# Optimization experiments

Measured on AMD Instinct MI355X. Metric: run time of the kernel, lower is better.

The kernel has to match this reference:

```python
"""Two layers of a chunk-causal hybrid streaming encoder (parallel short-conv + multi-head latent attention mixers, Griffin-style gated merge, sandwich RMSNorm, SwiGLU FFN), run for two request groups with shared weights.

Inputs:
  x_prompt    (BATCH, SEQ, D_MODEL)          first SEQ frames of BATCH new streams (positions 0..SEQ-1)
  x_sample    (DEC_BATCH, DEC_SEQ, D_MODEL)  next DEC_SEQ frames of DEC_BATCH running streams (positions PAST_LEN..)
  state_conv  (DEPTH, DEC_BATCH, CONV_W-1, D_CONV)   last 2 rows of the gated conv input u = C * (W_in x)
  cache_ckv   (DEPTH, DEC_BATCH, PAST_LEN, KV_LORA)  normalised MLA compressed KV latent of the past frames
  cache_krope (DEPTH, DEC_BATCH, PAST_LEN, QK_ROPE)  decoupled rotary key (rotated) of the past frames
  weights stacked along a leading DEPTH axis.
Outputs (tuple):
  y_prompt           (BATCH, SEQ, D_MODEL)
  y_sample           (DEC_BATCH, DEC_SEQ, D_MODEL)
  new_conv_prompt    (DEPTH, BATCH, CONV_W-1, D_CONV)
  new_ckv_prompt     (DEPTH, BATCH, SEQ, KV_LORA)
  new_krope_prompt   (DEPTH, BATCH, SEQ, QK_ROPE)
  new_conv_sample    (DEPTH, DEC_BATCH, CONV_W-1, D_CONV)
  new_ckv_sample     (DEPTH, DEC_BATCH, DEC_SEQ, KV_LORA)
  new_krope_sample   (DEPTH, DEC_BATCH, DEC_SEQ, QK_ROPE)
"""
import jax, jax.numpy as jnp
from jax import lax

D_MODEL = 1024
BATCH = 16
SEQ = 2048
DEPTH = 2
DEC_BATCH = 8
DEC_SEQ = 32
PAST_LEN = 2048

CHUNK = 64
D_CONV = 1024
CONV_W = 3
N_HEADS = 16
QK_NOPE = 64
QK_ROPE = 32
V_HEAD = 64
Q_LORA = 384
KV_LORA = 256
D_FF = 2816
ROPE_THETA = 10000.0
EPS = 1e-6
Q_BLOCK = 128
ATTN_SCALE = (QK_NOPE + QK_ROPE) ** -0.5
NEG_INF = -1e30
D_IN = 3 * D_CONV + Q_LORA + KV_LORA + QK_ROPE + 2 * D_MODEL


def rmsnorm(x, g):
    xf = x.astype(jnp.float32)
    y = xf * lax.rsqrt(jnp.mean(xf * xf, axis=-1, keepdims=True) + EPS)
    return (y * g.astype(jnp.float32)).astype(x.dtype)


def apply_rope(x, pos):
    half = QK_ROPE // 2
    inv = ROPE_THETA ** (-jnp.arange(half, dtype=jnp.float32) / half)
    ang = pos.astype(jnp.float32)[:, None] * inv[None, :]
    cos = jnp.cos(ang)[None, :, None, :]
    sin = jnp.sin(ang)[None, :, None, :]
    xf = x.astype(jnp.float32)
    x1, x2 = xf[..., :half], xf[..., half:]
    return jnp.concatenate([x1 * cos - x2 * sin, x1 * sin + x2 * cos], axis=-1).astype(x.dtype)


def attend_block(q_nope, q_rope, q_pos, k_nope, k_rope, v, k_pos):
    s = (jnp.einsum('bqhn,bkhn->bhqk', q_nope, k_nope)
         + jnp.einsum('bqhr,bkr->bhqk', q_rope, k_rope))
    s = s.astype(jnp.float32) * ATTN_SCALE
    mask = (k_pos // CHUNK)[None, :] <= (q_pos // CHUNK)[:, None]
    s = jnp.where(mask[None, None], s, jnp.float32(NEG_INF))
    p = jax.nn.softmax(s, axis=-1).astype(v.dtype)
    return jnp.einsum('bhqk,bkhv->bqhv', p, v)


def mixer(h, pos, conv_hist, ckv_past, krope_past, k_pos, w_in, norm_q, norm_kv,
          w_uq, w_ukv, conv_w, w_conv_out, w_attn_out, w_merge):
    bsz, s_len, _ = h.shape
    proj = h @ w_in
    o1, o2, o3 = D_CONV, 2 * D_CONV, 3 * D_CONV
    o4 = o3 + Q_LORA
    o5 = o4 + KV_LORA
    o6 = o5 + QK_ROPE
    o7 = o6 + D_MODEL
    b_g, c_g, xin, q_lat, ckv, k_r, g_a, g_b = jnp.split(proj, [o1, o2, o3, o4, o5, o6, o7], axis=-1)

    u = c_g * xin
    u_ext = jnp.concatenate([conv_hist, u], axis=1)
    conv = (conv_w[0] * u_ext[:, 0:s_len] + conv_w[1] * u_ext[:, 1:s_len + 1]
            + conv_w[2] * u_ext[:, 2:s_len + 2])
    y_a = (b_g * conv) @ w_conv_out
    new_conv = u_ext[:, -(CONV_W - 1):]

    q = (rmsnorm(q_lat, norm_q) @ w_uq).reshape(bsz, s_len, N_HEADS, QK_NOPE + QK_ROPE)
    q_nope, q_rope = q[..., :QK_NOPE], apply_rope(q[..., QK_NOPE:], pos)
    c_new = rmsnorm(ckv, norm_kv)
    kr_new = apply_rope(k_r[:, :, None, :], pos)[:, :, 0]
    if ckv_past is None:
        c_all, kr_all = c_new, kr_new
    else:
        c_all = jnp.concatenate([ckv_past, c_new], axis=1)
        kr_all = jnp.concatenate([krope_past, kr_new], axis=1)
    n_keys = c_all.shape[1]
    kv = (c_all @ w_ukv).reshape(bsz, n_keys, N_HEADS, QK_NOPE + V_HEAD)
    k_nope, v = kv[..., :QK_NOPE], kv[..., QK_NOPE:]
    if ckv_past is None:
        n_blk = s_len // Q_BLOCK
        qn_b = jnp.moveaxis(q_nope.reshape(bsz, n_blk, Q_BLOCK, N_HEADS, QK_NOPE), 1, 0)
        qr_b = jnp.moveaxis(q_rope.reshape(bsz, n_blk, Q_BLOCK, N_HEADS, QK_ROPE), 1, 0)
        pos_b = pos.reshape(n_blk, Q_BLOCK)
        out = lax.map(lambda a: attend_block(a[0], a[1], a[2], k_nope, kr_all, v, k_pos),
                      (qn_b, qr_b, pos_b))
        attn = jnp.moveaxis(out, 0, 1).reshape(bsz, s_len, N_HEADS * V_HEAD)
    else:
        attn = attend_block(q_nope, q_rope, pos, k_nope, kr_all, v, k_pos).reshape(bsz, s_len, N_HEADS * V_HEAD)
    y_b = attn @ w_attn_out

    mixed = (jax.nn.sigmoid(g_a) * y_a + jax.nn.sigmoid(g_b) * y_b) @ w_merge
    return mixed, new_conv, c_new, kr_new


def layer(x, pos, k_pos, conv_hist, ckv_past, krope_past, w_in, norm_attn_pre, norm_attn_post,
          norm_q, norm_kv, w_uq, w_ukv, conv_w, w_conv_out, w_attn_out, w_merge,
          norm_ffn_pre, norm_ffn_post, w_gate_up, w_down):
    m, new_conv, c_new, kr_new = mixer(rmsnorm(x, norm_attn_pre), pos, conv_hist, ckv_past, krope_past,
                                       k_pos, w_in, norm_q, norm_kv, w_uq, w_ukv, conv_w,
                                       w_conv_out, w_attn_out, w_merge)
    x = x + rmsnorm(m, norm_attn_post)
    gu = rmsnorm(x, norm_ffn_pre) @ w_gate_up
    f = (jax.nn.silu(gu[..., :D_FF]) * gu[..., D_FF:]) @ w_down
    x = x + rmsnorm(f, norm_ffn_post)
    return x, new_conv, c_new, kr_new


def setup_inputs(seed: int = 0) -> dict:
    key = jax.random.key(seed)
    ks = jax.random.split(key, 24)
    f32 = jnp.float32

    def nrm(k, shape, scale):
        return jax.random.normal(k, shape, f32) * scale

    def gain(k, n):
        return 1.0 + 0.05 * jax.random.normal(k, (DEPTH, n), f32)

    return {
        "x_prompt": nrm(ks[0], (BATCH, SEQ, D_MODEL), 1.0),
        "x_sample": nrm(ks[1], (DEC_BATCH, DEC_SEQ, D_MODEL), 1.0),
        "state_conv": nrm(ks[2], (DEPTH, DEC_BATCH, CONV_W - 1, D_CONV), 1.0),
        "cache_ckv": nrm(ks[3], (DEPTH, DEC_BATCH, PAST_LEN, KV_LORA), 1.0),
        "cache_krope": nrm(ks[4], (DEPTH, DEC_BATCH, PAST_LEN, QK_ROPE), 1.0),
        "w_in": nrm(ks[5], (DEPTH, D_MODEL, D_IN), D_MODEL ** -0.5),
        "norm_attn_pre": gain(ks[6], D_MODEL),
        "norm_attn_post": gain(ks[7], D_MODEL),
        "norm_q": gain(ks[8], Q_LORA),
        "norm_kv": gain(ks[9], KV_LORA),
        "w_uq": nrm(ks[10], (DEPTH, Q_LORA, N_HEADS * (QK_NOPE + QK_ROPE)), Q_LORA ** -0.5),
        "w_ukv": nrm(ks[11], (DEPTH, KV_LORA, N_HEADS * (QK_NOPE + V_HEAD)), KV_LORA ** -0.5),
        "conv_w": nrm(ks[12], (DEPTH, CONV_W, D_CONV), CONV_W ** -0.5),
        "w_conv_out": nrm(ks[13], (DEPTH, D_CONV, D_MODEL), D_CONV ** -0.5),
        "w_attn_out": nrm(ks[14], (DEPTH, N_HEADS * V_HEAD, D_MODEL), (N_HEADS * V_HEAD) ** -0.5),
        "w_merge": nrm(ks[15], (DEPTH, D_MODEL, D_MODEL), D_MODEL ** -0.5),
        "norm_ffn_pre": gain(ks[16], D_MODEL),
        "norm_ffn_post": gain(ks[17], D_MODEL),
        "w_gate_up": nrm(ks[18], (DEPTH, D_MODEL, 2 * D_FF), D_MODEL ** -0.5),
        "w_down": nrm(ks[19], (DEPTH, D_FF, D_MODEL), D_FF ** -0.5),
    }


def reference(x_prompt, x_sample, state_conv, cache_ckv, cache_krope, w_in, norm_attn_pre,
              norm_attn_post, norm_q, norm_kv, w_uq, w_ukv, conv_w, w_conv_out, w_attn_out,
              w_merge, norm_ffn_pre, norm_ffn_post, w_gate_up, w_down):
    s_p = x_prompt.shape[1]
    s_s = x_sample.shape[1]
    past = cache_ckv.shape[2]
    pos_p = jnp.arange(s_p, dtype=jnp.int32)
    pos_s = past + jnp.arange(s_s, dtype=jnp.int32)
    kpos_s = jnp.arange(past + s_s, dtype=jnp.int32)
    hist_p = jnp.zeros((x_prompt.shape[0], CONV_W - 1, D_CONV), x_prompt.dtype)

    xp, xs = x_prompt, x_sample
    conv_p, ckv_p, kr_p, conv_s, ckv_s, kr_s = [], [], [], [], [], []
    for l in range(DEPTH):
        w = (w_in[l], norm_attn_pre[l], norm_attn_post[l], norm_q[l], norm_kv[l], w_uq[l], w_ukv[l],
             conv_w[l], w_conv_out[l], w_attn_out[l], w_merge[l], norm_ffn_pre[l], norm_ffn_post[l],
             w_gate_up[l], w_down[l])
        xp, nc, cn, kn = layer(xp, pos_p, pos_p, hist_p, None, None, *w)
        conv_p.append(nc); ckv_p.append(cn); kr_p.append(kn)
        xs, nc, cn, kn = layer(xs, pos_s, kpos_s, state_conv[l], cache_ckv[l], cache_krope[l], *w)
        conv_s.append(nc); ckv_s.append(cn); kr_s.append(kn)

    return (xp, xs, jnp.stack(conv_p), jnp.stack(ckv_p), jnp.stack(kr_p),
            jnp.stack(conv_s), jnp.stack(ckv_s), jnp.stack(kr_s))
```

## Files before the change

### kernel.hip

```cpp
#include <hip/hip_runtime.h>
#include <hip/hip_cooperative_groups.h>
#include <cstdio>
#include <cstdint>
namespace cg = cooperative_groups;
constexpr int NWAVES = 8;
constexpr int D = 1024, TP = 32768, TS = 256, T = TP + TS, SEQ = 2048, NB = 16, DB = 8, DSEQ = 32, PAST = 2048, SKEYS = PAST + DSEQ, KT = TP + DB * SKEYS;
constexpr int DIN = 5792, DINP = 5888, QL = 384, KVL = 256, RP = 32, DFF = 2816, NH = 16, LATP = 768;
constexpr int G0_ROWS = 16384, G1_ROWS = T - G0_ROWS, G1_KEYS = KT - G0_ROWS, VT_LD = 33024;
constexpr float EPS = 1e-6f;
constexpr float QSCALE = 0.10206207261596577f * 1.4426950408889634f;
static_assert(T % 256 == 0 && G1_ROWS % 256 == 0 && G1_KEYS % 256 == 0 && KT % 256 == 0 && G1_KEYS == VT_LD, "tiles");
constexpr size_t O_Y = 0, O_CONV_P = (size_t)T * D, O_CKV_P = O_CONV_P + 2 * NB * 2 * D, O_KR_P = O_CKV_P + (size_t)2 * TP * KVL, O_CONV_S = O_KR_P + (size_t)2 * TP * RP,
                 O_CKV_S = O_CONV_S + 2 * DB * 2 * D, O_KR_S = O_CKV_S + (size_t)2 * TS * KVL, O_END = O_KR_S + (size_t)2 * TS * RP;
static_assert(O_END == 52936704, "d_out size");
constexpr size_t MiB = 1u << 20, U1 = (size_t)T * D * 2;
constexpr size_t WS_RSA = 256 * 1024, WS_RSB = 512 * 1024;
constexpr size_t WS_ROPE = 1 * MiB, WS_W = 2 * MiB, WS_R0 = 40 * MiB, WS_R1 = WS_R0 + U1, WS_R2 = WS_R1 + U1, WS_R3 = WS_R2 + U1, WS_R6 = WS_R3 + 178 * MiB;
constexpr size_t WS_QLN = WS_R6, WS_CALL = WS_QLN + (size_t)T * QL * 2, WS_KR = WS_CALL + (size_t)KT * KVL * 2, WS_END = WS_KR + (size_t)KT * RP * 2;
constexpr size_t W_IN = 0, W_UQ = W_IN + (size_t)DINP * D, W_UK = W_UQ + (size_t)1536 * QL, W_UV = W_UK + (size_t)1024 * KVL, W_CONV = W_UV + (size_t)1024 * KVL,
                 W_ATTN = W_CONV + (size_t)D * D, W_MERGE = W_ATTN + (size_t)D * D, W_GU = W_MERGE + (size_t)D * D, W_DOWN = W_GU + (size_t)2 * DFF * D, W_END = W_DOWN + (size_t)D * DFF;
static_assert(WS_W + W_END * 2 <= WS_R0, "weights fit");
constexpr size_t WS_BG = WS_R3, WS_U = WS_R3 + U1, WS_LAT = WS_R3 + 2 * U1;
constexpr size_t WS_QN = WS_R3, WS_QR = WS_QN + (size_t)G1_ROWS * 1024 * 2, WS_KN = WS_QR + (size_t)G1_ROWS * 512 * 2, WS_VT = WS_KN + (size_t)G1_KEYS * 1024 * 2, WS_GEND = WS_VT + (size_t)1024 * VT_LD * 2;
static_assert(WS_GEND <= WS_R6 && WS_LAT + (size_t)T * LATP * 2 <= WS_R6 && WS_R3 + (size_t)T * DFF * 2 <= WS_R6, "R3 region");
// ... 420 lines not shown
      for (int i = blockIdx.x * 512 + F.tid; i < DB * PAST * KVL / 8; i += F.G * 512) { const int e = i * 8, b = e / (PAST * KVL), r = e % (PAST * KVL);
          const f32x4 a = *(const f32x4*)(cc + e), c = *(const f32x4*)(cc + e + 4);
          *(u32x4*)(Call + (size_t)(TP + b * SKEYS) * KVL + r) = (u32x4){pk2(a[0], a[1]), pk2(a[2], a[3]), pk2(c[0], c[1]), pk2(c[2], c[3])}; }
      for (int i = blockIdx.x * 512 + F.tid; i < DB * PAST * RP / 8; i += F.G * 512) { const int e = i * 8, b = e / (PAST * RP), r = e % (PAST * RP);
          const f32x4 a = *(const f32x4*)(ck + e), c = *(const f32x4*)(ck + e + 4);
          *(u32x4*)(KR + (size_t)(TP + b * SKEYS) * RP + r) = (u32x4){pk2(a[0], a[1]), pk2(a[2], a[3]), pk2(c[0], c[1]), pk2(c[2], c[3])}; } }
    float cw0[16], cw1[16], cw2[16];
    ld16f(cw0, F.in[12] + (size_t)l * 3 * D + 16 * lane); ld16f(cw1, F.in[12] + (size_t)l * 3 * D + D + 16 * lane); ld16f(cw2, F.in[12] + (size_t)l * 3 * D + 2 * D + 16 * lane);
    float gq[8], gk[8];
#pragma unroll
    for (int i = 0; i < 8; ++i) { gq[i] = lane < 48 ? F.in[8][l * QL + 8 * lane + i] : 0.f; gk[i] = lane < 32 ? F.in[9][l * KVL + 8 * lane + i] : 0.f; }
    const int gw = blockIdx.x * NWAVES + F.wave, NGW = F.G * NWAVES;
    for (int run = gw; run < T / 8; run += NGW) {
        const int t0 = run * 8; const bool smp = t0 >= TP;
        const int b = smp ? (t0 - TP) / DSEQ : t0 / SEQ, s0 = smp ? (t0 - TP) % DSEQ : t0 % SEQ, slen = smp ? DSEQ : SEQ;
        float up1[16], up2[16];
        if (s0 == 0) {
            if (smp) { const float* hs = F.in[2] + ((size_t)(l * DB + b) * 2) * D + 16 * lane; ld16f(up2, hs); ld16f(up1, hs + D); }
            else {
#pragma unroll
                for (int i = 0; i < 16; ++i) { up1[i] = 0.f; up2[i] = 0.f; } }
        } else { ld16bf(up1, U + (size_t)(t0 - 1) * D + 16 * lane); ld16bf(up2, U + (size_t)(t0 - 2) * D + 16 * lane); }
#pragma unroll 1
        for (int i4 = 0; i4 < 8; i4 += 2) {
            u32x4 rU[2][2], rB[2][2], rQ[2], rC[2]; unsigned rR1[2], rR2[2];
#pragma unroll
            for (int q = 0; q < 2; ++q) { const int t = t0 + i4 + q; const bf16_t* lat = LAT + (size_t)t * LATP;
                rU[q][0] = *(const u32x4*)(U + (size_t)t * D + 16 * lane); rU[q][1] = *(const u32x4*)(U + (size_t)t * D + 16 * lane + 8);
                rB[q][0] = *(const u32x4*)(Bg + (size_t)t * D + 16 * lane); rB[q][1] = *(const u32x4*)(Bg + (size_t)t * D + 16 * lane + 8);
                rQ[q] = (u32x4){0u, 0u, 0u, 0u}; rC[q] = rQ[q]; rR1[q] = 0u; rR2[q] = 0u;
                if (lane < 48) rQ[q] = *(const u32x4*)(lat + 8 * lane);
                if (lane < 32) rC[q] = *(const u32x4*)(lat + QL + 8 * lane);
                if (lane < 16) { rR1[q] = lat[QL + KVL + lane]; rR2[q] = lat[QL + KVL + 16 + lane]; } }
#pragma unroll
            for (int q = 0; q < 2; ++q) {
            const int t = t0 + i4 + q, s = s0 + i4 + q;
            float uc[16], bg[16], y[16];
            cvt16(uc, rU[q][0], rU[q][1]); cvt16(bg, rB[q][0], rB[q][1]);
#pragma unroll
            for (int i = 0; i < 16; ++i) y[i] = bg[i] * (cw0[i] * up2[i] + cw1[i] * up1[i] + cw2[i] * uc[i]);
            *(u32x4*)(YAin + (size_t)t * D + 16 * lane) = (u32x4){pk2(y[0], y[1]), pk2(y[2], y[3]), pk2(y[4], y[5]), pk2(y[6], y[7])};
            *(u32x4*)(YAin + (size_t)t * D + 16 * lane + 8) = (u32x4){pk2(y[8], y[9]), pk2(y[10], y[11]), pk2(y[12], y[13]), pk2(y[14], y[15])};
            if (s >= slen - 2) {
                float* oc = smp ? F.out + O_CONV_S + ((size_t)(l * DB + b) * 2 + (s - (slen - 2))) * D : F.out + O_CONV_P + ((size_t)(l * NB + b) * 2 + (s - (slen - 2))) * D;
#pragma unroll
                for (int j = 0; j < 4; ++j) *(f32x4*)(oc + 16 * lane + 4 * j) = (f32x4){uc[4 * j], uc[4 * j + 1], uc[4 * j + 2], uc[4 * j + 3]};
            }
#pragma unroll
            for (int i = 0; i < 16; ++i) { up2[i] = up1[i]; up1[i] = uc[i]; }
            const size_t krow = smp ? (size_t)(TP + b * SKEYS + PAST + s) : (size_t)t;
            const int pos = smp ? PAST + s : s;
            { float v[8]; const u32x4 w = rQ[q];
              v[0] = bflo(w.x); v[1] = bfhi(w.x); v[2] = bflo(w.y); v[3] = bfhi(w.y); v[4] = bflo(w.z); v[5] = bfhi(w.z); v[6] = bflo(w.w); v[7] = bfhi(w.w);
              float ss = 0.f;
#pragma unroll
              for (int i = 0; i < 8; ++i) ss += v[i] * v[i];
              const float r = rsqrtf(wave_sum(ss) * (1.f / QL) + EPS);
              if (lane < 48) *(u32x4*)(QLn + (size_t)t * QL + 8 * lane) = (u32x4){pk2(v[0] * r * gq[0], v[1] * r * gq[1]), pk2(v[2] * r * gq[2], v[3] * r * gq[3]), pk2(v[4] * r * gq[4], v[5] * r * gq[5]), pk2(v[6] * r * gq[6], v[7] * r * gq[7])}; }
            { float v[8]; const u32x4 w = rC[q];
              v[0] = bflo(w.x); v[1] = bfhi(w.x); v[2] = bflo(w.y); v[3] = bfhi(w.y); v[4] = bflo(w.z); v[5] = bfhi(w.z); v[6] = bflo(w.w); v[7] = bfhi(w.w);
              float ss = 0.f;
#pragma unroll
              for (int i = 0; i < 8; ++i) ss += v[i] * v[i];
              const float r = rsqrtf(wave_sum(ss) * (1.f / KVL) + EPS);
              if (lane < 32) {
#pragma unroll
                  for (int i = 0; i < 8; ++i) v[i] = v[i] * r * gk[i];
                  float* oc = smp ? F.out + O_CKV_S + ((size_t)l * TS + (t - TP)) * KVL : F.out + O_CKV_P + ((size_t)l * TP + t) * KVL;
                  *(f32x4*)(oc + 8 * lane) = (f32x4){v[0], v[1], v[2], v[3]}; *(f32x4*)(oc + 8 * lane + 4) = (f32x4){v[4], v[5], v[6], v[7]};
                  *(u32x4*)(Call + krow * KVL + 8 * lane) = (u32x4){pk2(v[0], v[1]), pk2(v[2], v[3]), pk2(v[4], v[5]), pk2(v[6], v[7])}; } }
            if (lane < 16) { const float x1 = __uint_as_float(rR1[q] << 16), x2 = __uint_as_float(rR2[q] << 16); const float c = rope[pos * 32 + lane], sn = rope[pos * 32 + 16 + lane];
                const float o1 = x1 * c - x2 * sn, o2 = x1 * sn + x2 * c;
                float* ok = smp ? F.out + O_KR_S + ((size_t)l * TS + (t - TP)) * RP : F.out + O_KR_P + ((size_t)l * TP + t) * RP;
                ok[lane] = o1; ok[16 + lane] = o2;
                KR[krow * RP + lane] = (bf16_t)(pk2(o1, o1) & 0xffffu); KR[krow * RP + 16 + lane] = (bf16_t)(pk2(o2, o2) & 0xffffu); }
            }
        }
    }
}
namespace att {
constexpr int KP = 208, VP = 144, KB = 64 * KP, VB = 64 * VP, BUFB = KB + VB;
struct Ptrs { const bf16_t *Qn, *Qr, *Kn, *Vt, *KR; bf16_t* ATT; const float* rope; };
__device__ __forceinline__ float fmax3(float a, float b, float c) { return fmaxf(fmaxf(a, b), c); }
__device__ __forceinline__ void tile_core(const bf16x8 (&kf)[2][6], const bf16x8 (&vf)[2][4], const bf16x8 (&qf)[6], float& m, float& l, f32x16 (&o)[2], int nvalid, int hi) {
    f32x16 p0, p1;
#pragma unroll
    for (int r = 0; r < 16; ++r) { p0[r] = 0.f; p1[r] = 0.f; }
#pragma unroll
    for (int d0 = 0; d0 < 6; ++d0) { p0 = __builtin_amdgcn_mfma_f32_32x32x16_bf16(kf[0][d0], qf[d0], p0, 0, 0, 0); p1 = __builtin_amdgcn_mfma_f32_32x32x16_bf16(kf[1][d0], qf[d0], p1, 0, 0, 0); }
    if (nvalid < 64) {
#pragma unroll
        for (int r = 0; r < 16; ++r) { const int kv = (r & 3) + 8 * (r >> 2) + 4 * hi; if (kv >= nvalid) p0[r] = -1e30f; if (kv + 32 >= nvalid) p1[r] = -1e30f; }
    }
    float rm = fmax3(p0[0], p0[1], p1[0]);
#pragma unroll
    for (int r = 1; r < 16; ++r) rm = fmax3(rm, p0[r], p1[r]);
    rm = fmaxf(rm, __shfl_xor(rm, 32));
    if (__any(rm > m)) { const float mn = fmaxf(m, rm), f = __builtin_amdgcn_exp2f(m - mn); l *= f; m = mn;
#pragma unroll
        for (int r = 0; r < 16; ++r) { o[0][r] *= f; o[1][r] *= f; } }
    float s = 0.f;
#pragma unroll
    for (int r = 0; r < 16; ++r) { p0[r] = __builtin_amdgcn_exp2f(p0[r] - m); p1[r] = __builtin_amdgcn_exp2f(p1[r] - m); s += p0[r] + p1[r]; }
    l += s;
    bf16x8 pa[4];
    { u32x4 w;
      w = (u32x4){pk2(p0[0], p0[1]), pk2(p0[2], p0[3]), pk2(p0[4], p0[5]), pk2(p0[6], p0[7])}; pa[0] = __builtin_bit_cast(bf16x8, w);
      w = (u32x4){pk2(p0[8], p0[9]), pk2(p0[10], p0[11]), pk2(p0[12], p0[13]), pk2(p0[14], p0[15])}; pa[1] = __builtin_bit_cast(bf16x8, w);
      w = (u32x4){pk2(p1[0], p1[1]), pk2(p1[2], p1[3]), pk2(p1[4], p1[5]), pk2(p1[6], p1[7])}; pa[2] = __builtin_bit_cast(bf16x8, w);
      w = (u32x4){pk2(p1[8], p1[9]), pk2(p1[10], p1[11]), pk2(p1[12], p1[13]), pk2(p1[14], p1[15])}; pa[3] = __builtin_bit_cast(bf16x8, w); }
#pragma unroll
    for (int db = 0; db < 2; ++db)
#pragma unroll
        for (int s4 = 0; s4 < 4; ++s4) o[db] = __builtin_amdgcn_mfma_f32_32x32x16_bf16(vf[db][s4], pa[s4], o[db], 0, 0, 0);
}
__device__ __forceinline__ void load_q(bf16x8 (&qf)[6], const bf16_t* qn, const bf16_t* qr, const float* rp, int hi) {
#pragma unroll
    for (int d0 = 0; d0 < 4; ++d0) qf[d0] = *(const bf16x8*)(qn + d0 * 16 + hi * 8);
    const u32x4 a = *(const u32x4*)(qr + hi * 8), b = *(const u32x4*)(qr + 16 + hi * 8);
    const f32x4 c0 = *(const f32x4*)(rp + hi * 8), c1 = *(const f32x4*)(rp + hi * 8 + 4), s0 = *(const f32x4*)(rp + 16 + hi * 8), s1 = *(const f32x4*)(rp + 16 + hi * 8 + 4);
    const float x1[8] = {bflo(a.x), bfhi(a.x), bflo(a.y), bfhi(a.y), bflo(a.z), bfhi(a.z), bflo(a.w), bfhi(a.w)};
    const float x2[8] = {bflo(b.x), bfhi(b.x), bflo(b.y), bfhi(b.y), bflo(b.z), bfhi(b.z), bflo(b.w), bfhi(b.w)};
    const float cs[8] = {c0[0], c0[1], c0[2], c0[3], c1[0], c1[1], c1[2], c1[3]}, sn[8] = {s0[0], s0[1], s0[2], s0[3], s1[0], s1[1], s1[2], s1[3]};
    float o1[8], o2[8];
#pragma unroll
    for (int j = 0; j < 8; ++j) { o1[j] = x1[j] * cs[j] - x2[j] * sn[j]; o2[j] = x1[j] * sn[j] + x2[j] * cs[j]; }
    u32x4 w1 = (u32x4){pk2(o1[0], o1[1]), pk2(o1[2], o1[3]), pk2(o1[4], o1[5]), pk2(o1[6], o1[7])}, w2 = (u32x4){pk2(o2[0], o2[1]), pk2(o2[2], o2[3]), pk2(o2[4], o2[5]), pk2(o2[6], o2[7])};
    qf[4] = __builtin_bit_cast(bf16x8, w1); qf[5] = __builtin_bit_cast(bf16x8, w2);
}
__device__ __forceinline__ void prompt_unit(LAS unsigned char* lds, const Ptrs& P, int qloc0, int qglob0, int kloc0, int kglob0, int h, int qb) {
    int tid_ = threadIdx.x; asm volatile("" : "+v"(tid_));
    const int tid = tid_, lane = tid & 63, r32 = lane & 31, hi = lane >> 5; const int wid = __builtin_amdgcn_readfirstlane(tid >> 6);
    const int NTL = 4 * qb + 4, cq = 4 * qb + (wid >> 1);
    bf16x8 qf[6];
    { const int ql = qloc0 + 32 * wid + r32, pos = qb * 256 + 32 * wid + r32;
      load_q(qf, P.Qn + (size_t)ql * 1024 + h * 64, P.Qr + (size_t)ql * 512 + h * 32, P.rope + pos * 32, hi); }
    const bf16_t* kn_src = P.Kn + (size_t)(kloc0 + (tid >> 3)) * 1024 + h * 64 + (tid & 7) * 8;
    const bf16_t* vt_src = P.Vt + (size_t)(h * 64 + (tid >> 3)) * VT_LD + kloc0 + (tid & 7) * 8;
    const bf16_t* kr_src = P.KR + (size_t)(kglob0 + ((tid & 255) >> 2)) * 32 + (tid & 3) * 8;
    const int k_w = (tid >> 3) * KP + (tid & 7) * 16, r_w = ((tid & 255) >> 2) * KP + 128 + (tid & 3) * 16;
    const int v_w = KB + (tid >> 3) * VP + ((tid & 7) >> 1) * 32 + (tid & 1) * 8;
    u32x4 kreg, vreg, rreg = (u32x4){0u, 0u, 0u, 0u};
    kreg = *(const u32x4*)kn_src; vreg = *(const u32x4*)vt_src; if (tid < 256) rreg = *(const u32x4*)kr_src;
    *(LAS u32x4*)(lds + k_w) = kreg; if (tid < 256) *(LAS u32x4*)(lds + r_w) = rreg;
    *(LAS u32x2*)(lds + v_w) = (u32x2){vreg.x, vreg.y}; *(LAS u32x2*)(lds + v_w + 16) = (u32x2){vreg.z, vreg.w};
    __syncthreads();
    float m = -1e30f, l = 0.f; f32x16 o[2];
#pragma unroll
    for (int r = 0; r < 16; ++r) { o[0][r] = 0.f; o[1][r] = 0.f; }
    for (int j = 0; j < NTL; ++j) {
        const bool more = j + 1 < NTL;
        if (more) { kreg = *(const u32x4*)(kn_src + (size_t)(j + 1) * 64 * 1024); vreg = *(const u32x4*)(vt_src + (j + 1) * 64); if (tid < 256) rreg = *(const u32x4*)(kr_src + (size_t)(j + 1) * 64 * 32); }
        if (j <= cq) {
            const LAS unsigned char* buf = lds + (j & 1) * BUFB;
            bf16x8 kf[2][6], vf[2][4];
#pragma unroll
            for (int kb = 0; kb < 2; ++kb)
#pragma unroll
                for (int d0 = 0; d0 < 6; ++d0) kf[kb][d0] = *(const LAS bf16x8*)(buf + (kb * 32 + r32) * KP + d0 * 32 + hi * 16);
#pragma unroll
            for (int db = 0; db < 2; ++db)
#pragma unroll
                for (int s4 = 0; s4 < 4; ++s4) vf[db][s4] = *(const LAS bf16x8*)(buf + KB + (db * 32 + r32) * VP + s4 * 32 + hi * 16);
            tile_core(kf, vf, qf, m, l, o, 64, hi);
        }
        if (more) { LAS unsigned char* nb = lds + ((j + 1) & 1) * BUFB;
            *(LAS u32x4*)(nb + k_w) = kreg; if (tid < 256) *(LAS u32x4*)(nb + r_w) = rreg;
            *(LAS u32x2*)(nb + v_w) = (u32x2){vreg.x, vreg.y}; *(LAS u32x2*)(nb + v_w + 16) = (u32x2){vreg.z, vreg.w}; }
        __syncthreads();
    }
    l += __shfl_xor(l, 32);
    const float inv = 1.0f / l;
    bf16_t* orow = P.ATT + (size_t)(qglob0 + 32 * wid + r32) * 1024 + h * 64;
#pragma unroll
    for (int db = 0; db < 2; ++db)
#pragma unroll
        for (int g = 0; g < 4; ++g) { u32x2 w; w.x = pk2(o[db][4 * g] * inv, o[db][4 * g + 1] * inv); w.y = pk2(o[db][4 * g + 2] * inv, o[db][4 * g + 3] * inv);
            *(u32x2*)(orow + 32 * db + 8 * g + 4 * hi) = w; }
}
__device__ __forceinline__ void sample_unit(LAS unsigned char* lds, const Ptrs& P, int b, int h) {
    int tid_ = threadIdx.x; asm volatile("" : "+v"(tid_));
    const int tid = tid_, lane = tid & 63, r32 = lane & 31, hi = lane >> 5; const int wid = __builtin_amdgcn_readfirstlane(tid >> 6);
    const int qglob0 = TP + b * DSEQ, qloc0 = qglob0 - G0_ROWS, kglob0 = TP + b * SKEYS, kloc0 = kglob0 - G0_ROWS;
    bf16x8 qf[6];
    load_q(qf, P.Qn + (size_t)(qloc0 + r32) * 1024 + h * 64, P.Qr + (size_t)(qloc0 + r32) * 512 + h * 32, P.rope + (PAST + r32) * 32, hi);
    float m = -1e30f, l = 0.f; f32x16 o[2];
#pragma unroll
    for (int r = 0; r < 16; ++r) { o[0][r] = 0.f; o[1][r] = 0.f; }
    constexpr int NTS = (SKEYS + 63) / 64;
    for (int j = wid; j < NTS; j += NWAVES) {
        const int nvalid = (SKEYS - j * 64) < 64 ? (SKEYS - j * 64) : 64;
        bf16x8 kf[2][6], vf[2][4];
#pragma unroll
        for (int kb = 0; kb < 2; ++kb) { int key = j * 64 + kb * 32 + r32; key = key < SKEYS ? key : SKEYS - 1;
            const bf16_t* kn = P.Kn + (size_t)(kloc0 + key) * 1024 + h * 64 + hi * 8; const bf16_t* kr = P.KR + (size_t)(kglob0 + key) * 32 + hi * 8;
#pragma unroll
            for (int d0 = 0; d0 < 4; ++d0) kf[kb][d0] = *(const bf16x8*)(kn + d0 * 16);
            kf[kb][4] = *(const bf16x8*)(kr); kf[kb][5] = *(const bf16x8*)(kr + 16); }
#pragma unroll
        for (int db = 0; db < 2; ++db) { const bf16_t* vr = P.Vt + (size_t)(h * 64 + db * 32 + r32) * VT_LD + kloc0 + j * 64 + 4 * hi;
#pragma unroll
            for (int s4 = 0; s4 < 4; ++s4) { u32x2 a = (u32x2){0u, 0u}, c = (u32x2){0u, 0u};
                if (16 * s4 + 4 * hi < nvalid) a = *(const u32x2*)(vr + 16 * s4); if (16 * s4 + 8 + 4 * hi < nvalid) c = *(const u32x2*)(vr + 16 * s4 + 8);
                const u32x4 w = (u32x4){a.x, a.y, c.x, c.y}; vf[db][s4] = __builtin_bit_cast(bf16x8, w); } }
        tile_core(kf, vf, qf, m, l, o, nvalid, hi);
    }
    l += __shfl_xor(l, 32);
    LAS float* OL = (LAS float*)lds + wid * (32 * 68); LAS float* ML = (LAS float*)(lds + NWAVES * 32 * 68 * 4);
#pragma unroll
    for (int db = 0; db < 2; ++db)
#pragma unroll
        for (int g = 0; g < 4; ++g) *(LAS f32x4*)(OL + r32 * 68 + 32 * db + 8 * g + 4 * hi) = (f32x4){o[db][4 * g], o[db][4 * g + 1], o[db][4 * g + 2], o[db][4 * g + 3]};
    if (hi == 0) { ML[wid * 64 + r32] = m; ML[wid * 64 + 32 + r32] = l; }
    __syncthreads();
    { const int q = tid >> 4, d = (tid & 15) * 4; float M = -1e30f;
#pragma unroll
      for (int w = 0; w < NWAVES; ++w) M = fmaxf(M, ML[w * 64 + q]);
      float L = 0.f; f32x4 acc = (f32x4){0.f, 0.f, 0.f, 0.f};
#pragma unroll
      for (int w = 0; w < NWAVES; ++w) { const float f = __builtin_amdgcn_exp2f(ML[w * 64 + q] - M); L += f * ML[w * 64 + 32 + q]; acc = acc + *(const LAS f32x4*)((LAS float*)lds + w * (32 * 68) + q * 68 + d) * f; }
      const float inv = 1.0f / L; u32x2 wv; wv.x = pk2(acc[0] * inv, acc[1] * inv); wv.y = pk2(acc[2] * inv, acc[3] * inv);
      *(u32x2*)(P.ATT + (size_t)(qglob0 + q) * 1024 + h * 64 + d) = wv; }
    __syncthreads();
}
__device__ __forceinline__ void attn_phase(LAS unsigned char* lds, const Ptrs& P, int g, int G) {
    const int vb = (G % 8 == 0) ? (int)((blockIdx.x & 7) * (G >> 3) + (blockIdx.x >> 3)) : (int)blockIdx.x;
    for (int pi = vb; pi < 512; pi += G) { const int combo = pi >> 2, s = pi & 3, bl = combo >> 4, h = combo & 15;
        const int brow_glob = (g * 8 + bl) * SEQ, brow_loc = brow_glob - g * G0_ROWS;
#pragma unroll 1
        for (int hf = 0; hf < 2; ++hf) { const int qb = hf ? 7 - s : s; prompt_unit(lds, P, brow_loc + qb * 256, brow_glob + qb * 256, brow_loc, brow_glob, h, qb); } }
    if (g == 1) for (int ui = blockIdx.x; ui < DB * NH; ui += G) sample_unit(lds, P, ui >> 4, ui & 15);
}
}
#define XB_TMO      128
#define XB_XCNT(j)  (256  + 64 * (j))
#define XB_XSUB(j)  (1280 + 64 * (j))
#define XB_XGEN(j)  (2304 + 64 * (j))
#define XB_TOP      3328
#define XB_TOPGEN   3392
#define XCD_BAR_WORDS 3456
#define XB_SPIN_CAP (1u << 18)

__device__ __forceinline__ unsigned xb_ld(unsigned* p)              { return __hip_atomic_load(p, __ATOMIC_RELAXED, __HIP_MEMORY_SCOPE_AGENT); }
__device__ __forceinline__ unsigned xb_add(unsigned* p, unsigned v) { return __hip_atomic_fetch_add(p, v, __ATOMIC_RELAXED, __HIP_MEMORY_SCOPE_AGENT); }
__device__ __forceinline__ unsigned xb_xcc_id() { return (unsigned)__builtin_amdgcn_s_getreg((3 << 11) | 20) & 0xFu; }
#define XB_SPIN(cond, bar) do { unsigned _sp = 0; while (cond) { __builtin_amdgcn_s_sleep(1); \
    if ((++_sp & 255u) == 0u) { if (xb_ld(&(bar)[XB_TMO])) break; if (_sp > XB_SPIN_CAP) { atomicAdd(&(bar)[XB_TMO], 1u); break; } } } } while (0)

struct XcdBarrier {
    unsigned* bar; unsigned x;
    volatile __attribute__((address_space(3))) unsigned* st;
};

__device__ __forceinline__ XcdBarrier xcd_barrier_post(unsigned* bar, volatile __attribute__((address_space(3))) unsigned* st) {
    XcdBarrier b; b.bar = bar; b.x = xb_xcc_id(); b.st = st;
    if (threadIdx.x == 0) (void)xb_add(&bar[XB_XCNT(b.x)], 1u);
    return b;
}
__device__ __forceinline__ void xcd_barrier_complete(unsigned* bar, unsigned x, unsigned& nloc, unsigned& nx) {
    const unsigned G = gridDim.x * gridDim.y * gridDim.z;
    unsigned sum, cnt, mine, sp = 0u;
    for (;;) {
        sum = 0u; cnt = 0u; mine = 0u;
#pragma unroll
        for (unsigned j = 0; j < 16; ++j) { const unsigned c = xb_ld(&bar[XB_XCNT(j)]); sum += c; cnt += (c > 0u) ? 1u : 0u; mine = (j == x) ? c : mine; }
        if (sum == G) break;
        __builtin_amdgcn_s_sleep(1);
        if ((++sp & 255u) == 0u) { if (xb_ld(&bar[XB_TMO])) break; if (sp > XB_SPIN_CAP) { atomicAdd(&bar[XB_TMO], 1u); break; } }
    }
    nloc = mine > 0u ? mine : 1u; nx = cnt > 0u ? cnt : 1u;
}

__device__ __forceinline__ void xcd_barrier(const XcdBarrier& b) {
    asm volatile("s_waitcnt vmcnt(0)" ::: "memory");
    __syncthreads();
    if (threadIdx.x == 0) {
        unsigned* bar = b.bar;
        __builtin_amdgcn_s_waitcnt(0);
        unsigned nloc = b.st[0], nx = b.st[1];
        if (nloc == 0u) { xcd_barrier_complete(bar, b.x, nloc, nx); b.st[0] = nloc; b.st[1] = nx; }
        const unsigned old = xb_add(&bar[XB_XSUB(b.x)], 1u);
        const unsigned gen = old / nloc;
        if (old + 1u == (gen + 1u) * nloc) {
            __builtin_amdgcn_fence(__ATOMIC_RELEASE, "agent");
            asm volatile("s_waitcnt vmcnt(0)" ::: "memory");
            const unsigned og = xb_add(&bar[XB_TOP], 1u);
            const unsigned tg = og / nx;
            if (og + 1u == (tg + 1u) * nx) xb_add(&bar[XB_TOPGEN], 1u);
            else XB_SPIN(xb_ld(&bar[XB_TOPGEN]) == tg, bar);
            __builtin_amdgcn_fence(__ATOMIC_ACQUIRE, "agent");
            xb_add(&bar[XB_XGEN(b.x)], 1u);
            asm volatile("s_waitcnt vmcnt(0)" ::: "memory");
        } else {
            XB_SPIN(xb_ld(&bar[XB_XGEN(b.x)]) == gen, bar);
            __builtin_amdgcn_fence(__ATOMIC_ACQUIRE, "agent");
            asm volatile("s_waitcnt vmcnt(0)" ::: "memory");
        }
    }
    __syncthreads();
}

__device__ __forceinline__ void small_gemm(LAS unsigned char* lds, unsigned char* ws, size_t oA, size_t oB, int N_out, int K, int kind, size_t oO, int ldc, int G) {
    int tid_ = threadIdx.x; asm volatile("" : "+v"(tid_));
    const int tid = tid_, lane = tid & 63, r32 = lane & 31, hi = lane >> 5; const int wid = __builtin_amdgcn_readfirstlane(tid >> 6);
    const int kq = wid & 3, rh = wid >> 2;
    const bool paired = kind == pg8::EK_SWIGLU;
    const int nitems = 4 * (N_out / 64);
    const bf16_t* A = (const bf16_t*)(ws + oA) + (size_t)TP * K; const bf16_t* Bt = (const bf16_t*)(ws + oB);
    const int kslice = K / 4, k0 = kq * kslice;
    LAS float* PA = (LAS float*)lds; LAS float* PB = (LAS float*)(lds + 65536);
    for (int it = blockIdx.x; it < nitems; it += G) {
        const int rb = it & 3, cg = it >> 2;
        int browa, ocol;
        if (paired) { const int tile = cg >> 1, half = cg & 1; browa = tile * 256 + half * 64; ocol = tile * 128 + half * 64; } else { browa = cg * 64; ocol = cg * 64; }
        const bf16_t* ap = A + (size_t)(rb * 64 + rh * 32 + r32) * K + k0 + 8 * hi;
        const bf16_t* bp0 = Bt + (size_t)(browa + r32) * K + k0 + 8 * hi;
        f32x16 ca[2], cb[2];
#pragma unroll
        for (int r = 0; r < 16; ++r) { ca[0][r] = 0.f; ca[1][r] = 0.f; cb[0][r] = 0.f; cb[1][r] = 0.f; }
        if (paired) {
#pragma unroll 2
            for (int k = 0; k < kslice; k += 16) {
                const bf16x8 af = *(const bf16x8*)(ap + k);
                const bf16x8 b0 = *(const bf16x8*)(bp0 + k), b1 = *(const bf16x8*)(bp0 + (size_t)32 * K + k), b2 = *(const bf16x8*)(bp0 + (size_t)128 * K + k), b3 = *(const bf16x8*)(bp0 + (size_t)160 * K + k);
                ca[0] = __builtin_amdgcn_mfma_f32_32x32x16_bf16(af, b0, ca[0], 0, 0, 0); ca[1] = __builtin_amdgcn_mfma_f32_32x32x16_bf16(af, b1, ca[1], 0, 0, 0);
                cb[0] = __builtin_amdgcn_mfma_f32_32x32x16_bf16(af, b2, cb[0], 0, 0, 0); cb[1] = __builtin_amdgcn_mfma_f32_32x32x16_bf16(af, b3, cb[1], 0, 0, 0);
            }
        } else {
#pragma unroll 4
            for (int k = 0; k < kslice; k += 16) {
                const bf16x8 af = *(const bf16x8*)(ap + k);
                const bf16x8 b0 = *(const bf16x8*)(bp0 + k), b1 = *(const bf16x8*)(bp0 + (size_t)32 * K + k);
                ca[0] = __builtin_amdgcn_mfma_f32_32x32x16_bf16(af, b0, ca[0], 0, 0, 0); ca[1] = __builtin_amdgcn_mfma_f32_32x32x16_bf16(af, b1, ca[1], 0, 0, 0);
            }
        }
#pragma unroll
        for (int nb = 0; nb < 2; ++nb)
#pragma unroll
            for (int r = 0; r < 16; ++r) { PA[((kq * 4 + rh * 2 + nb) * 16 + r) * 64 + lane] = ca[nb][r]; if (paired) PB[((kq * 4 + rh * 2 + nb) * 16 + r) * 64 + lane] = cb[nb][r]; }
        __syncthreads();
        { const int blk = tid >> 7, r = (tid >> 3) & 15, h2 = (tid >> 2) & 1, g = tid & 3;
          f32x4 v0 = (f32x4){0.f, 0.f, 0.f, 0.f}, v1 = v0, w0 = v0, w1 = v0;
#pragma unroll
          for (int q = 0; q < 4; ++q) { const int o = ((q * 4 + blk) * 16 + r) * 64 + h2 * 32 + 8 * g;
              v0 = v0 + *(const LAS f32x4*)(PA + o); v1 = v1 + *(const LAS f32x4*)(PA + o + 4);
              if (paired) { w0 = w0 + *(const LAS f32x4*)(PB + o); w1 = w1 + *(const LAS f32x4*)(PB + o + 4); } }
          const int orow = TP + rb * 64 + (blk >> 1) * 32 + (r & 3) + 8 * (r >> 2) + 4 * h2, c = ocol + (blk & 1) * 32 + 8 * g;
          const size_t off = (size_t)orow * ldc + c; bf16_t* O = (bf16_t*)(ws + oO);
          if (kind == pg8::EK_SWIGLU) {
              { const float rr = ((const float*)(ws + WS_RSB))[orow]; v0 = v0 * rr; v1 = v1 * rr; w0 = w0 * rr; w1 = w1 * rr; }
#pragma unroll
              for (int i = 0; i < 4; ++i) { v0[i] = v0[i] * pg8::sigm(v0[i]) * w0[i]; v1[i] = v1[i] * pg8::sigm(v1[i]) * w1[i]; }
          } else if (kind == pg8::EK_GATE) { const u32x4 gg = *(const u32x4*)((const bf16_t*)(ws + WS_R1) + off);
              v0[0] *= bflo(gg.x); v0[1] *= bfhi(gg.x); v0[2] *= bflo(gg.y); v0[3] *= bfhi(gg.y); v1[0] *= bflo(gg.z); v1[1] *= bfhi(gg.z); v1[2] *= bflo(gg.w); v1[3] *= bfhi(gg.w);
          } else if (kind == pg8::EK_COMBINE) { const u32x4 y = *(const u32x4*)((const bf16_t*)(ws + WS_R1) + off); const u32x4 gg = *(const u32x4*)((const bf16_t*)(ws + WS_R2) + off);
              v0[0] = bflo(y.x) + bflo(gg.x) * v0[0]; v0[1] = bfhi(y.x) + bfhi(gg.x) * v0[1]; v0[2] = bflo(y.y) + bflo(gg.y) * v0[2]; v0[3] = bfhi(y.y) + bfhi(gg.y) * v0[3];
              v1[0] = bflo(y.z) + bflo(gg.z) * v1[0]; v1[1] = bfhi(y.z) + bfhi(gg.z) * v1[1]; v1[2] = bflo(y.w) + bflo(gg.w) * v1[2]; v1[3] = bfhi(y.w) + bfhi(gg.w) * v1[3]; }
          *(u32x4*)(O + off) = (u32x4){pk2(v0[0], v0[1]), pk2(v0[2], v0[3]), pk2(v1[0], v1[1]), pk2(v1[2], v1[3])}; }
        __syncthreads();
    }
}

constexpr int NSTEP = 18;
__host__ __device__ constexpr bool step_sync(int l, int s) { return !(s == 3 || s == 4 || s == 5 || s == 8 || s == 9 || (s == 0 && l != 0)); }
__device__ __forceinline__ void run_gemm(Frame& F, int s) {
    unsigned char* ws = F.ws;
    const int grp = (s >= 8) ? 1 : 0;
    size_t oA = WS_R0, oB = WS_W, oO = WS_R1;
    int M = T, N = D, K = D, kind = pg8::EK_PLAIN, ldc = 1024, rot = 0; float scale = 1.f;
    if (s == 1) { oB = WS_W + W_IN * 2; N = DINP; kind = pg8::EK_WIN; oO = WS_BG; }
    else if (s == 3) { oB = WS_W + W_CONV * 2; kind = pg8::EK_GATE; oO = WS_R1; }
    else if (s == 4 || s == 8) { oA = WS_QLN + (size_t)grp * G0_ROWS * QL * 2; oB = WS_W + W_UQ * 2; M = grp ? G1_ROWS : G0_ROWS; N = 1536; K = QL; kind = pg8::EK_Q; oO = WS_QN; scale = QSCALE; rot = grp ? 0 : 128; }
    else if (s == 5 || s == 9) { oA = WS_CALL + (size_t)grp * G0_ROWS * KVL * 2; oB = WS_W + W_UK * 2; M = grp ? G1_KEYS : G0_ROWS; N = 1024; K = KVL; oO = WS_KN; rot = grp ? 112 : 0; }
    else if (s == 6 || s == 10) { oA = WS_W + W_UV * 2; oB = WS_CALL + (size_t)grp * G0_ROWS * KVL * 2; M = 1024; N = grp ? G1_KEYS : G0_ROWS; K = KVL; oO = WS_VT; ldc = VT_LD; rot = grp ? 104 : 0; }
    else if (s == 12) { oB = WS_W + W_ATTN * 2; kind = pg8::EK_COMBINE; oO = WS_R3; }
    else if (s == 13) { oA = WS_R3; oB = WS_W + W_MERGE * 2; oO = WS_R3 + U1; }
    else if (s == 15) { oA = WS_R2; oB = WS_W + W_GU * 2; N = 2 * DFF; kind = pg8::EK_SWIGLU; oO = WS_R3; ldc = DFF; }
    else { oA = WS_R3; oB = WS_W + W_DOWN * 2; K = DFF; oO = WS_R1; }
    const bool split_sample = (s == 3 || s == 12 || s == 13 || s == 15 || s == 16);
    if (split_sample) M = TP;
    const pg8::bf16_t* Ap = (s == 1) ? (const pg8::bf16_t*)(F.out + O_Y) : (const pg8::bf16_t*)(ws + oA);
    const pg8::Gemm g{Ap, (const pg8::bf16_t*)(ws + oB), M, N, K};
    const pg8::EpiX E{kind, ws, oO, ldc, scale, (s == 15) ? WS_RSB : WS_RSA, (s == 1 || s == 15) ? 1 : 0};
    pg8::StaticOrder S; S.init(g.M, g.N, F.G, (int)((blockIdx.x + rot) % F.G));
    pg8::gemm_phase<pg8::EpiX, pg8::StaticOrder, true, true>(F.lds, g, S, E);
    if (split_sample) small_gemm(F.lds, ws, oA, oB, kind == pg8::EK_SWIGLU ? N / 2 : N, K, kind, oO, ldc, F.G);
}

__global__ void __launch_bounds__(NWAVES * 64, 2) fwd_mega(Args args) {
    extern __shared__ __attribute__((aligned(16))) unsigned char lds_raw[];
    cg::grid_group grid = cg::this_grid();
    Frame F;
    F.lds = (LAS unsigned char*)lds_raw; F.tid = threadIdx.x; F.lane = F.tid & 63; F.wave = __builtin_amdgcn_readfirstlane(F.tid >> 6); F.G = gridDim.x;
    F.in = args.in;
    F.out = args.out; F.ws = args.ws;
    volatile LAS unsigned* bst = (volatile LAS unsigned*)(F.lds + 131072);
    if (F.tid < 64) bst[F.tid] = 0u;
    __syncthreads();
    XcdBarrier bar = xcd_barrier_post((unsigned*)(args.ws) + 1024, bst + 8);
    for (int vst = args.st_lo * 2; vst < args.st_hi * 2; ++vst) {
        const int st = vst >> 1, rep = vst & 1;
        const int l = st / NSTEP, s = st % NSTEP;
        { int t_ = threadIdx.x; asm volatile("" : "+v"(t_)); F.tid = t_; F.lane = t_ & 63; F.wave = __builtin_amdgcn_readfirstlane(t_ >> 6); }
#ifndef PROBE_GEMM
#define PROBE_GEMM 0
#endif
#ifndef PROBE_ATT
#define PROBE_ATT 0
#endif
        const bool is_g = (s == 1 || s == 4 || s == 5 || s == 6 || s == 8 || s == 9 || s == 10 || s == 12 || s == 13 || s == 15 || s == 16);
        const int reps = ((PROBE_GEMM && is_g) || (PROBE_ATT && (s == 7 || s == 11))) ? 2 : 1;
        if (rep >= reps) continue;
        if (l == 0 && (s == 0 || s == 17)) convert_weights(F, s == 0 ? 0 : 1);
        if (s == 0) { if (l == 0) { build_rope(F); phase_norm_in(F); } }
        else if (s == 2) phase_c(F, l);
        else if (s == 7 || s == 11) {
            att::Ptrs P; P.Qn = (const bf16_t*)(F.ws + WS_QN); P.Qr = (const bf16_t*)(F.ws + WS_QR); P.Kn = (const bf16_t*)(F.ws + WS_KN); P.Vt = (const bf16_t*)(F.ws + WS_VT);
            P.KR = (const bf16_t*)(F.ws + WS_KR); P.ATT = (bf16_t*)(F.ws + WS_R0); P.rope = (const float*)(F.ws + WS_ROPE);
            att::attn_phase(F.lds, P, s == 7 ? 0 : 1, F.G);
        }
        else if (s == 14) phase_h(F, l);
        else if (s == 17) phase_k(F, l);
        else run_gemm(F, s);
        if (rep + 1 == reps && step_sync(l, s) && st + 1 < args.st_hi) { if (args.st_lo < 0) grid.sync(); else xcd_barrier(bar); }
    }
}

#ifndef MK_MULTI
#define MK_MULTI 0
#endif
extern "C" void kernel_launch(void* const* d_in, const int* in_sizes, int n_in, void* d_out, int out_size, void* d_ws, size_t ws_size, hipStream_t stream) {
    static int grid_blocks = 0;
    if (grid_blocks == 0) {
        if (n_in != 20 || out_size != (int)O_END || ws_size < WS_END) { fprintf(stderr, "kernel_launch: unexpected shapes n_in %d out %d ws %zu (need %zu)\n", n_in, out_size, ws_size, (size_t)WS_END); grid_blocks = -1; return; }
        int dev = 0, cus = 0, per_cu = 0;
        (void)hipGetDevice(&dev); (void)hipDeviceGetAttribute(&cus, hipDeviceAttributeMultiprocessorCount, dev);
        (void)hipFuncSetAttribute((const void*)fwd_mega, hipFuncAttributeMaxDynamicSharedMemorySize, LDS_BYTES);
        (void)hipOccupancyMaxActiveBlocksPerMultiprocessor(&per_cu, (const void*)fwd_mega, NWAVES * 64, LDS_BYTES);
        if (per_cu < 1) per_cu = 1;
        if (cus <= 0) cus = 256;
        grid_blocks = cus * per_cu;
    }
    if (grid_blocks < 0) return;
    Args a{};
    for (int i = 0; i < 20; ++i) a.in[i] = (const float*)d_in[i];
    a.out = (float*)d_out; a.ws = (unsigned char*)d_ws;
    (void)hipMemsetAsync(d_ws, 0, 65536, stream);
#if MK_MULTI
    int lo = 0;
    for (int st = 0; st < 2 * NSTEP; ++st) {
        if (step_sync(st / NSTEP, st % NSTEP) || st + 1 == 2 * NSTEP) { a.st_lo = lo; a.st_hi = st + 1; hipLaunchKernelGGL(fwd_mega, dim3(grid_blocks), dim3(NWAVES * 64), LDS_BYTES, stream, a); lo = st + 1; }
    }
#else
    a.st_lo = 0; a.st_hi = 2 * NSTEP;
    void* params[] = {&a};
    hipError_t e = hipLaunchCooperativeKernel((const void*)fwd_mega, dim3(grid_blocks), dim3(NWAVES * 64), params, LDS_BYTES, stream);
    if (e != hipSuccess) fprintf(stderr, "cooperative launch failed: %s (grid %d)\n", hipGetErrorString(e), grid_blocks);
#endif
}
```

Measured before the change: 3.742 ms.

## Shrink small-GEMM tiles to 32x32 with 8-way split-K for more work items

The small decode-side GEMM now uses 32x32 output tiles per work item instead of 64x64, and splits K across all 8 waves instead of 4 K-slices times 2 row halves. This makes many more work items (8*N/32 vs 4*N/64), so more blocks of the persistent grid stay busy on the small 256-row problem. The cost is re-reading the same A/B data across more items, reducing more partial sums through LDS, and leaving half the threads idle in the epilogue.

```diff
diff --git a/kernel.hip b/kernel.hip
--- a/kernel.hip
+++ b/kernel.hip
@@ -746,50 +746,47 @@
 
 __device__ __forceinline__ void small_gemm(LAS unsigned char* lds, unsigned char* ws, size_t oA, size_t oB, int N_out, int K, int kind, size_t oO, int ldc, int G) {
     int tid_ = threadIdx.x; asm volatile("" : "+v"(tid_));
-    const int tid = tid_, lane = tid & 63, r32 = lane & 31, hi = lane >> 5; const int wid = __builtin_amdgcn_readfirstlane(tid >> 6);
-    const int kq = wid & 3, rh = wid >> 2;
+    const int tid = tid_, lane = tid & 63, r32 = lane & 31, hi = lane >> 5; const int kq = __builtin_amdgcn_readfirstlane(tid >> 6);
     const bool paired = kind == pg8::EK_SWIGLU;
-    const int nitems = 4 * (N_out / 64);
+    const int nitems = 8 * (N_out / 32);
     const bf16_t* A = (const bf16_t*)(ws + oA) + (size_t)TP * K; const bf16_t* Bt = (const bf16_t*)(ws + oB);
-    const int kslice = K / 4, k0 = kq * kslice;
-    LAS float* PA = (LAS float*)lds; LAS float* PB = (LAS float*)(lds + 65536);
+    const int kslice = K / 8, k0 = kq * kslice;
+    LAS float* PA = (LAS float*)lds; LAS float* PB = (LAS float*)(lds + 32768);
     for (int it = blockIdx.x; it < nitems; it += G) {
-        const int rb = it & 3, cg = it >> 2;
+        const int rb = it & 7, cg = it >> 3;
         int browa, ocol;
-        if (paired) { const int tile = cg >> 1, half = cg & 1; browa = tile * 256 + half * 64; ocol = tile * 128 + half * 64; } else { browa = cg * 64; ocol = cg * 64; }
-        const bf16_t* ap = A + (size_t)(rb * 64 + rh * 32 + r32) * K + k0 + 8 * hi;
-        const bf16_t* bp0 = Bt + (size_t)(browa + r32) * K + k0 + 8 * hi;
-        f32x16 ca[2], cb[2];
-#pragma unroll
-        for (int r = 0; r < 16; ++r) { ca[0][r] = 0.f; ca[1][r] = 0.f; cb[0][r] = 0.f; cb[1][r] = 0.f; }
+        if (paired) { const int tile = cg >> 2, q4 = cg & 3; browa = tile * 256 + q4 * 32; ocol = tile * 128 + q4 * 32; } else { browa = cg * 32; ocol = cg * 32; }
+        const bf16_t* ap = A + (size_t)(rb * 32 + r32) * K + k0 + 8 * hi;
+        const bf16_t* bp = Bt + (size_t)(browa + r32) * K + k0 + 8 * hi;
+        f32x16 ca, cb;
+#pragma unroll
+        for (int r = 0; r < 16; ++r) { ca[r] = 0.f; cb[r] = 0.f; }
         if (paired) {
-#pragma unroll 2
-            for (int k = 0; k < kslice; k += 16) {
-                const bf16x8 af = *(const bf16x8*)(ap + k);
-                const bf16x8 b0 = *(const bf16x8*)(bp0 + k), b1 = *(const bf16x8*)(bp0 + (size_t)32 * K + k), b2 = *(const bf16x8*)(bp0 + (size_t)128 * K + k), b3 = *(const bf16x8*)(bp0 + (size_t)160 * K + k);
-                ca[0] = __builtin_amdgcn_mfma_f32_32x32x16_bf16(af, b0, ca[0], 0, 0, 0); ca[1] = __builtin_amdgcn_mfma_f32_32x32x16_bf16(af, b1, ca[1], 0, 0, 0);
-                cb[0] = __builtin_amdgcn_mfma_f32_32x32x16_bf16(af, b2, cb[0], 0, 0, 0); cb[1] = __builtin_amdgcn_mfma_f32_32x32x16_bf16(af, b3, cb[1], 0, 0, 0);
+#pragma unroll 4
+            for (int k = 0; k < kslice; k += 32) {
+                const bf16x8 a0 = *(const bf16x8*)(ap + k), a1 = *(const bf16x8*)(ap + k + 16);
+                const bf16x8 b0 = *(const bf16x8*)(bp + k), b1 = *(const bf16x8*)(bp + k + 16), c0 = *(const bf16x8*)(bp + (size_t)128 * K + k), c1 = *(const bf16x8*)(bp + (size_t)128 * K + k + 16);
+                ca = __builtin_amdgcn_mfma_f32_32x32x16_bf16(a0, b0, ca, 0, 0, 0); ca = __builtin_amdgcn_mfma_f32_32x32x16_bf16(a1, b1, ca, 0, 0, 0);
+                cb = __builtin_amdgcn_mfma_f32_32x32x16_bf16(a0, c0, cb, 0, 0, 0); cb = __builtin_amdgcn_mfma_f32_32x32x16_bf16(a1, c1, cb, 0, 0, 0);
             }
         } else {
 #pragma unroll 4
-            for (int k = 0; k < kslice; k += 16) {
-                const bf16x8 af = *(const bf16x8*)(ap + k);
-                const bf16x8 b0 = *(const bf16x8*)(bp0 + k), b1 = *(const bf16x8*)(bp0 + (size_t)32 * K + k);
-                ca[0] = __builtin_amdgcn_mfma_f32_32x32x16_bf16(af, b0, ca[0], 0, 0, 0); ca[1] = __builtin_amdgcn_mfma_f32_32x32x16_bf16(af, b1, ca[1], 0, 0, 0);
+            for (int k = 0; k < kslice; k += 32) {
+                const bf16x8 a0 = *(const bf16x8*)(ap + k), a1 = *(const bf16x8*)(ap + k + 16);
+                const bf16x8 b0 = *(const bf16x8*)(bp + k), b1 = *(const bf16x8*)(bp + k + 16);
+                ca = __builtin_amdgcn_mfma_f32_32x32x16_bf16(a0, b0, ca, 0, 0, 0); ca = __builtin_amdgcn_mfma_f32_32x32x16_bf16(a1, b1, ca, 0, 0, 0);
             }
         }
 #pragma unroll
-        for (int nb = 0; nb < 2; ++nb)
-#pragma unroll
-            for (int r = 0; r < 16; ++r) { PA[((kq * 4 + rh * 2 + nb) * 16 + r) * 64 + lane] = ca[nb][r]; if (paired) PB[((kq * 4 + rh * 2 + nb) * 16 + r) * 64 + lane] = cb[nb][r]; }
+        for (int r = 0; r < 16; ++r) { PA[(kq * 16 + r) * 64 + lane] = ca[r]; if (paired) PB[(kq * 16 + r) * 64 + lane] = cb[r]; }
         __syncthreads();
-        { const int blk = tid >> 7, r = (tid >> 3) & 15, h2 = (tid >> 2) & 1, g = tid & 3;
+        if (tid < 128) { const int r = tid >> 3, h2 = (tid >> 2) & 1, g = tid & 3;
           f32x4 v0 = (f32x4){0.f, 0.f, 0.f, 0.f}, v1 = v0, w0 = v0, w1 = v0;
 #pragma unroll
-          for (int q = 0; q < 4; ++q) { const int o = ((q * 4 + blk) * 16 + r) * 64 + h2 * 32 + 8 * g;
+          for (int q = 0; q < 8; ++q) { const int o = (q * 16 + r) * 64 + h2 * 32 + 8 * g;
               v0 = v0 + *(const LAS f32x4*)(PA + o); v1 = v1 + *(const LAS f32x4*)(PA + o + 4);
               if (paired) { w0 = w0 + *(const LAS f32x4*)(PB + o); w1 = w1 + *(const LAS f32x4*)(PB + o + 4); } }
-          const int orow = TP + rb * 64 + (blk >> 1) * 32 + (r & 3) + 8 * (r >> 2) + 4 * h2, c = ocol + (blk & 1) * 32 + 8 * g;
+          const int orow = TP + rb * 32 + (r & 3) + 8 * (r >> 2) + 4 * h2, c = ocol + 8 * g;
           const size_t off = (size_t)orow * ldc + c; bf16_t* O = (bf16_t*)(ws + oO);
           if (kind == pg8::EK_SWIGLU) {
               { const float rr = ((const float*)(ws + WS_RSB))[orow]; v0 = v0 * rr; v1 = v1 * rr; w0 = w0 * rr; w1 = w1 * rr; }
```

Result: no change. 3.709 ms (-0.9%).
